# Optimization experiments

Measured on AMD Instinct MI355X. Metric: run time of the kernel, lower is better.

The kernel has to match this reference:

```python
"""Hybrid chunk-causal streaming encoder trunk (DEPTH layers) with parallel gated token mixers.

Each layer:
  xn = RMSNorm(x)
  [aq|ak|av|mq|mk|mv|mo|i|f|ga|gm] = xn @ w_in   (single combined input projection)
  A = chunked band attention (own chunk + 8 previous chunks) with learned per-head
      clipped relative-position bias                      -> (B, S, 512)
  M = mLSTM matrix memory (exp input gate, sigmoid forget gate, running-max stabiliser),
      chunkwise-parallel form, causal short conv on q/k, headwise RMSNorm, sigmoid output gate
                                                          -> (B, S, 512)
  y = sigmoid(ga) * (A @ w_att_proj) + sigmoid(gm) * (M @ w_mlstm_proj)
  x = x + y @ w_out
  x = x + relu(RMSNorm(x) @ w_up)^2 @ w_down
Final RMSNorm.
Input x: (BATCH, SEQ, D_MODEL) float32; output: (BATCH, SEQ, D_MODEL).
"""
import math
import jax, jax.numpy as jnp
from jax import lax

D_MODEL = 1024
BATCH = 4
SEQ = 4096
DEPTH = 2

CHUNK = 64
NORM_EPS = 1e-6
ATT_HEADS = 8
ATT_HEAD_DIM = 64
ATT_WIDTH = ATT_HEADS * ATT_HEAD_DIM
LEFT_CHUNKS = 8
BAND_CHUNKS = LEFT_CHUNKS + 1
MAX_REL_DIST = 256
N_REL = 2 * MAX_REL_DIST + 1
MLSTM_HEADS = 4
MLSTM_HEAD_DIM = 128
MLSTM_WIDTH = MLSTM_HEADS * MLSTM_HEAD_DIM
CONV_WIDTH = 4
D_FF = 4 * D_MODEL
IN_SIZES = (ATT_WIDTH, ATT_WIDTH, ATT_WIDTH,
            MLSTM_WIDTH, MLSTM_WIDTH, MLSTM_WIDTH, MLSTM_WIDTH,
            MLSTM_HEADS, MLSTM_HEADS,
            D_MODEL, D_MODEL)
D_IN = 3 * ATT_WIDTH + 4 * MLSTM_WIDTH + 2 * MLSTM_HEADS + 2 * D_MODEL


def rms_norm(x, g):
    xf = x.astype(jnp.float32)
    y = xf * lax.rsqrt(jnp.mean(xf * xf, axis=-1, keepdims=True) + NORM_EPS)
    return (y * g.astype(jnp.float32)).astype(x.dtype)


def causal_depthwise_conv(x, w, bias):
    c = x.shape[-1]
    out = lax.conv_general_dilated(
        x, w[:, None, :].astype(x.dtype), window_strides=(1,),
        padding=[(CONV_WIDTH - 1, 0)], dimension_numbers=('NWC', 'WIO', 'NWC'),
        feature_group_count=c)
    return out + bias.astype(x.dtype)


def chunk_band_attention(q, k, v, rel_bias):
    b, s, h, d = q.shape
    nc = s // CHUNK
    f32 = jnp.float32
    qc = q.astype(f32).reshape(b, nc, CHUNK, h, d)
    pad = ((0, 0), (LEFT_CHUNKS, 0), (0, 0), (0, 0), (0, 0))
    kp = jnp.pad(k.astype(f32).reshape(b, nc, CHUNK, h, d), pad)
    vp = jnp.pad(v.astype(f32).reshape(b, nc, CHUNK, h, d), pad)
    kband = jnp.concatenate([kp[:, j:j + nc] for j in range(BAND_CHUNKS)], axis=2)
    vband = jnp.concatenate([vp[:, j:j + nc] for j in range(BAND_CHUNKS)], axis=2)
    scores = jnp.einsum('bclhd,bckhd->bchlk', qc, kband) * (1.0 / math.sqrt(d))
    t_idx = jnp.arange(CHUNK)[:, None]
    kb_idx = jnp.arange(BAND_CHUNKS * CHUNK)[None, :]
    rel = t_idx - kb_idx + LEFT_CHUNKS * CHUNK
    rel_idx = jnp.clip(rel, -MAX_REL_DIST, MAX_REL_DIST) + MAX_REL_DIST
    bias = rel_bias.astype(f32)[:, rel_idx]
    key_chunk = jnp.arange(nc)[:, None] - LEFT_CHUNKS + kb_idx // CHUNK
    valid = key_chunk >= 0
    scores = scores + bias[None, None]
    scores = jnp.where(valid[None, :, None, None, :], scores, -1e30)
    p = jax.nn.softmax(scores, axis=-1)
    out = jnp.einsum('bchlk,bckhd->bclhd', p, vband)
    return out.reshape(b, s, h * d).astype(q.dtype)


def mlstm_chunkwise(q, k, v, i_pre, f_pre):
    b, s, h, d = q.shape
    nc = s // CHUNK
    L = CHUNK
    f32 = jnp.float32
    q = q.astype(f32).reshape(b, nc, L, h, d)
    k = k.astype(f32).reshape(b, nc, L, h, d) * (1.0 / math.sqrt(d))
    v = v.astype(f32).reshape(b, nc, L, h, d)
    ig = i_pre.astype(f32).reshape(b, nc, L, h)
    logf = jax.nn.log_sigmoid(f_pre.astype(f32)).reshape(b, nc, L, h)
    bcum = jnp.cumsum(logf, axis=2)
    b_last = bcum[:, :, -1]
    a = b_last[:, :, None] - bcum + ig
    m_loc = jnp.max(a, axis=2)
    w = jnp.exp(a - m_loc[:, :, None])
    c_loc = jnp.einsum('bclh,bclhv,bclhk->bchvk', w, v, k)
    n_loc = jnp.einsum('bclh,bclhk->bchk', w, k)

    def step(carry, xs):
        c_prev, n_prev, m_prev = carry
        c_l, n_l, m_l, bl = xs
        m_new = jnp.maximum(bl + m_prev, m_l)
        s_prev = jnp.exp(bl + m_prev - m_new)
        s_loc = jnp.exp(m_l - m_new)
        c_new = s_prev[..., None, None] * c_prev + s_loc[..., None, None] * c_l
        n_new = s_prev[..., None] * n_prev + s_loc[..., None] * n_l
        return (c_new, n_new, m_new), (c_prev, n_prev, m_prev)

    init = (jnp.zeros((b, h, d, d), f32), jnp.zeros((b, h, d), f32), jnp.zeros((b, h), f32))
    xs = (jnp.moveaxis(c_loc, 1, 0), jnp.moveaxis(n_loc, 1, 0),
          jnp.moveaxis(m_loc, 1, 0), jnp.moveaxis(b_last, 1, 0))
    _, (c_st, n_st, m_st) = lax.scan(step, init, xs)
    c_st = jnp.moveaxis(c_st, 0, 1)
    n_st = jnp.moveaxis(n_st, 0, 1)
    m_st = jnp.moveaxis(m_st, 0, 1)

    g = bcum + m_st[:, :, None]
    dmat = bcum[:, :, :, None, :] - bcum[:, :, None, :, :] + ig[:, :, None, :, :]
    causal = jnp.tril(jnp.ones((L, L), dtype=bool))
    dmat = jnp.where(causal[None, None, :, :, None], dmat, -jnp.inf)
    m_t = jnp.maximum(g, jnp.max(dmat, axis=3))
    dw = jnp.exp(dmat - m_t[:, :, :, None, :])
    qk = jnp.einsum('bcthd,bcshd->bctsh', q, k) * dw
    inter = jnp.exp(g - m_t)
    num = (inter[..., None] * jnp.einsum('bchvk,bcthk->bcthv', c_st, q)
           + jnp.einsum('bctsh,bcshv->bcthv', qk, v))
    den = inter * jnp.einsum('bchk,bcthk->bcth', n_st, q) + jnp.sum(qk, axis=3)
    hout = num / jnp.maximum(jnp.abs(den), jnp.exp(-m_t))[..., None]
    return hout.reshape(b, s, h * d)


def hybrid_layer(x, mix_norm_g, w_in, conv_w, conv_b, b_igate, b_fgate, rel_bias,
                 mh_norm_g, w_att_proj, w_mlstm_proj, w_out, ffn_norm_g, w_up, w_down):
    bsz, s, _ = x.shape
    xn = rms_norm(x, mix_norm_g)
    proj = xn @ w_in
    points = []
    acc = 0
    for size in IN_SIZES[:-1]:
        acc += size
        points.append(acc)
    aq, ak, av, mq, mk, mv, mo, ipre, fpre, ga, gm = jnp.split(proj, points, axis=-1)

    att = chunk_band_attention(
        aq.reshape(bsz, s, ATT_HEADS, ATT_HEAD_DIM),
        ak.reshape(bsz, s, ATT_HEADS, ATT_HEAD_DIM),
        av.reshape(bsz, s, ATT_HEADS, ATT_HEAD_DIM), rel_bias)

    mqk = jax.nn.silu(causal_depthwise_conv(jnp.concatenate([mq, mk], axis=-1), conv_w, conv_b))
    mq_c, mk_c = jnp.split(mqk, [MLSTM_WIDTH], axis=-1)
    hm = mlstm_chunkwise(
        mq_c.reshape(bsz, s, MLSTM_HEADS, MLSTM_HEAD_DIM),
        mk_c.reshape(bsz, s, MLSTM_HEADS, MLSTM_HEAD_DIM),
        mv.reshape(bsz, s, MLSTM_HEADS, MLSTM_HEAD_DIM),
        ipre + b_igate, fpre + b_fgate)
    hm = rms_norm(hm.reshape(bsz, s, MLSTM_HEADS, MLSTM_HEAD_DIM),
                  mh_norm_g.reshape(MLSTM_HEADS, MLSTM_HEAD_DIM)).reshape(bsz, s, MLSTM_WIDTH)
    mlstm_out = (jax.nn.sigmoid(mo.astype(jnp.float32)) * hm).astype(x.dtype)

    y = jax.nn.sigmoid(ga) * (att @ w_att_proj) + jax.nn.sigmoid(gm) * (mlstm_out @ w_mlstm_proj)
    x = x + y @ w_out

    hn = rms_norm(x, ffn_norm_g)
    x = x + jnp.square(jax.nn.relu(hn @ w_up)) @ w_down
    return x


def setup_inputs(seed: int = 0) -> dict:
    key = jax.random.key(seed)
    ks = jax.random.split(key, 16)
    f32 = jnp.float32
    nrm = lambda k, shape, scale: jax.random.normal(k, shape, f32) * scale
    return {
        "x": nrm(ks[0], (BATCH, SEQ, D_MODEL), 1.0),
        "mix_norm_g": 1.0 + nrm(ks[1], (DEPTH, D_MODEL), 0.02),
        "w_in": nrm(ks[2], (DEPTH, D_MODEL, D_IN), D_MODEL ** -0.5),
        "conv_w": nrm(ks[3], (DEPTH, CONV_WIDTH, 2 * MLSTM_WIDTH), CONV_WIDTH ** -0.5),
        "conv_b": nrm(ks[4], (DEPTH, 2 * MLSTM_WIDTH), 0.01),
        "b_igate": nrm(ks[5], (DEPTH, MLSTM_HEADS), 0.1),
        "b_fgate": 3.0 + 3.0 * jax.random.uniform(ks[6], (DEPTH, MLSTM_HEADS), f32),
        "rel_bias": nrm(ks[7], (DEPTH, ATT_HEADS, N_REL), 0.2),
        "mh_norm_g": 1.0 + nrm(ks[8], (DEPTH, MLSTM_WIDTH), 0.02),
        "w_att_proj": nrm(ks[9], (DEPTH, ATT_WIDTH, D_MODEL), ATT_WIDTH ** -0.5),
        "w_mlstm_proj": nrm(ks[10], (DEPTH, MLSTM_WIDTH, D_MODEL), MLSTM_WIDTH ** -0.5),
        "w_out": nrm(ks[11], (DEPTH, D_MODEL, D_MODEL), D_MODEL ** -0.5),
        "ffn_norm_g": 1.0 + nrm(ks[12], (DEPTH, D_MODEL), 0.02),
        "w_up": nrm(ks[13], (DEPTH, D_MODEL, D_FF), D_MODEL ** -0.5),
        "w_down": nrm(ks[14], (DEPTH, D_FF, D_MODEL), D_FF ** -0.5),
        "final_norm_g": 1.0 + nrm(ks[15], (D_MODEL,), 0.02),
    }


def reference(x, mix_norm_g, w_in, conv_w, conv_b, b_igate, b_fgate, rel_bias, mh_norm_g,
              w_att_proj, w_mlstm_proj, w_out, ffn_norm_g, w_up, w_down, final_norm_g):
    for l in range(DEPTH):
        x = hybrid_layer(x, mix_norm_g[l], w_in[l], conv_w[l], conv_b[l], b_igate[l], b_fgate[l],
                         rel_bias[l], mh_norm_g[l], w_att_proj[l], w_mlstm_proj[l], w_out[l],
                         ffn_norm_g[l], w_up[l], w_down[l])
    return rms_norm(x, final_norm_g)
```

## Files before the change

kernel.hip:

```cpp
#include <hip/hip_runtime.h>
#include <cstdio>
#include <cstdint>

namespace pg8 {
#define PG8_LAS __attribute__((address_space(3)))
typedef unsigned short bf16_t;
typedef short bf16x8 __attribute__((ext_vector_type(8)));
typedef float f32x4 __attribute__((ext_vector_type(4)));
typedef unsigned u32x4 __attribute__((ext_vector_type(4)));
constexpr int BM = 256, BK = 64, HALF = 128, HTB = HALF * BK * 2  , STAGE_BYTES = 8 * HTB, NXCD = 8, WGM = 8;

__host__ __device__ __forceinline__ int lds_byte(int r, int c) { const int st = (r >> 4) * 2 + (c >> 5), rr = r & 15, cc = c & 31, ob = rr * 64 + cc * 2; return st * 1024 + (ob ^ (((ob >> 9) & 1) << 5)); }
__host__ __device__ __forceinline__ void stage_rc(int b, int& R, int& C) { const int st = b / 1024, sb = b % 1024, swz = sb ^ (((sb >> 9) & 1) << 5); R = (st >> 1) * 16 + swz / 64; C = (st & 1) * 32 + (swz % 64) / 2; }
__host__ __device__ __forceinline__ int perm32(int rho) { const int n = rho >> 4, i = rho & 15; return 8 * (i >> 2) + 4 * n + (i & 3); }

struct Unit { int pm, pn; };
struct Gemm { const bf16_t* A; const bf16_t* Bt; int M, N, K; };

struct StaticOrder {
    int nM, nN, nwg, G, c;
    __host__ __device__ void init(int M, int N, int G_, int c_) { nM = M / BM; nN = N / BM; nwg = nM * nN; G = G_; c = c_; }
    __host__ __device__ bool next(int i, Unit& u) const {
        const long L = (long)i * G + c; if (L >= nwg) return false;
        int wgid = (int)L; { const int q = nwg / NXCD, r = nwg % NXCD, xcd = wgid % NXCD, off = wgid / NXCD; wgid = (xcd < r ? xcd * (q + 1) : r * (q + 1) + (xcd - r) * q) + off; }
        const int nig = WGM * nN, gid = wgid / nig, fm = gid * WGM, gsz = (nM - fm) < WGM ? (nM - fm) : WGM;
        u.pm = fm + ((wgid % nig) % gsz); u.pn = (wgid % nig) / gsz; return true;
    }
    __device__ __forceinline__ void a_ready(const Unit&) const {}
    __device__ __forceinline__ void done(const Unit&) const {}
};

__device__ __forceinline__ unsigned cvt_pk_bf16(float lo, float hi) { unsigned r; asm volatile("v_cvt_pk_bf16_f32 %0, %1, %2" : "=v"(r) : "v"(lo), "v"(hi)); return r; }
__device__ __forceinline__ float bflo(unsigned w) { return __uint_as_float(w << 16); }
__device__ __forceinline__ float bfhi(unsigned w) { return __uint_as_float(w & 0xffff0000u); }
__device__ __forceinline__ float rstd_of(float ss) { return rsqrtf(ss * (1.0f / 1024.0f) + 1e-6f); }
__device__ __forceinline__ float sigm(float x) { return 1.0f / (1.0f + __expf(-x)); }
typedef unsigned u32x2 __attribute__((ext_vector_type(2)));

template <int mode> struct EpiAny {
    static constexpr bool PERM = true, AFTER_DRAIN = false;
    bf16_t* O; int ldc; const bf16_t* Z; const float* ssq_in; const float* base; float* outf; float* ssq_out; bf16_t* O2; int ldc2, split; int dry;
    __device__ __forceinline__ void operator()(const f32x4 (&acc)[2][2][4][2], const Unit& u, int wr, int wc, int fr, int fq) const {
        const int row0 = u.pm * BM + wr * 64 + fr, col0 = u.pn * BM + wc * 32 + 8 * fq;
#ifdef PROBE_REPEAT
        if (dry) { asm volatile("" :: "v"(acc[0][0][0][0][0]), "v"(acc[1][1][3][1][3])); return; }
#endif
        if (mode == 6) {
            float rs[2][8];
#pragma unroll
            for (int bj = 0; bj < 2; ++bj) { const f32x4 s0 = *(const f32x4*)(ssq_in + col0 + bj * HALF), s1 = *(const f32x4*)(ssq_in + col0 + bj * HALF + 4);
#pragma unroll
                for (int e = 0; e < 4; ++e) { rs[bj][e] = rstd_of(s0[e]); rs[bj][4 + e] = rstd_of(s1[e]); } }
#pragma unroll
            for (int ai = 0; ai < 2; ++ai)
#pragma unroll
                for (int m = 0; m < 4; ++m) {
                    const int row = row0 + ai * HALF + m * 16; bf16_t* rowp = O + (size_t)row * ldc + col0;
#pragma unroll
                    for (int bj = 0; bj < 2; ++bj) {
                        const f32x4 v0 = acc[ai][bj][m][0], v1 = acc[ai][bj][m][1];
                        u32x4 w; w.x = cvt_pk_bf16(v0[0] * rs[bj][0], v0[1] * rs[bj][1]); w.y = cvt_pk_bf16(v0[2] * rs[bj][2], v0[3] * rs[bj][3]);
                        w.z = cvt_pk_bf16(v1[0] * rs[bj][4], v1[1] * rs[bj][5]); w.w = cvt_pk_bf16(v1[2] * rs[bj][6], v1[3] * rs[bj][7]);
                        *(u32x4*)(rowp + bj * HALF) = w;
                    }
                }
        } else if (mode <= 1) {
            bf16_t* ob = O; int ld = ldc, cc = col0;
            if (mode == 0 && u.pn * BM >= split) { ob = O2; ld = ldc2; cc = col0 - split; }
#pragma unroll
            for (int ai = 0; ai < 2; ++ai)
#pragma unroll
                for (int m = 0; m < 4; ++m) {
                    const int row = row0 + ai * HALF + m * 16; const float rs = rstd_of(ssq_in[row]);
                    bf16_t* rowp = ob + (size_t)row * ld + cc;
#pragma unroll
                    for (int bj = 0; bj < 2; ++bj) {
                        f32x4 v0 = acc[ai][bj][m][0] * rs, v1 = acc[ai][bj][m][1] * rs;
                        if (mode == 1) {
#pragma unroll
                            for (int e = 0; e < 4; ++e) { const float a = fmaxf(v0[e], 0.f), b = fmaxf(v1[e], 0.f); v0[e] = a * a; v1[e] = b * b; }
                        }
                        u32x4 w; w.x = cvt_pk_bf16(v0[0], v0[1]); w.y = cvt_pk_bf16(v0[2], v0[3]); w.z = cvt_pk_bf16(v1[0], v1[1]); w.w = cvt_pk_bf16(v1[2], v1[3]);
                        *(u32x4*)(rowp + bj * HALF) = w;
                    }
                }
        } else if (mode == 2) {
#pragma unroll
            for (int ai = 0; ai < 2; ++ai)
#pragma unroll
// ... 137 lines not shown
            PG8_BAR; PG8_WAIT_L(0); PG8_MMA(1, 0, At, B0); PG8_BAR; PG8_SCHED;
            PG8_STAGE(PG8_SB(0, 1), b2 + hstep, voffB);
            PG8_WAIT_V(6); PG8_BAR; PG8_MMA(1, 1, At, B1); PG8_BAR;
            PG8_LDB(B0, 1, 0); PG8_SCHED; PG8_LDA(At, 1, 0); PG8_STAGE(PG8_SA(0, 1), a2 + hstep, voffA);
            PG8_WAIT_L(8); PG8_BAR; PG8_WAIT_L(0); PG8_MMA(0, 0, At, B0); PG8_BAR; PG8_SCHED;
            PG8_LDB(B1, 1, 1); PG8_STAGE(PG8_SB(1, 0), b3, voffB);
            PG8_BAR; PG8_WAIT_L(0); PG8_MMA(0, 1, At, B1); PG8_BAR;
            PG8_LDA(At, 1, 1); PG8_STAGE(PG8_SA(1, 0), a3, voffA);
            PG8_BAR; PG8_WAIT_L(0); PG8_MMA(1, 0, At, B0); PG8_BAR; PG8_SCHED;
            PG8_STAGE(PG8_SB(1, 1), b3 + hstep, voffB);
            PG8_WAIT_V(6); PG8_BAR; PG8_MMA(1, 1, At, B1); PG8_BAR;
            }
        }
        if constexpr (ALIGN_EPI) { if (wr == 0) PG8_BAR; }
        if constexpr (!Epi::AFTER_DRAIN) { E(acc, cur, wr, wc, fr, fq); S.done(cur); }
        if (!has_next) break;
#pragma unroll
        for (int a = 0; a < 2; ++a)
#pragma unroll
            for (int b = 0; b < 2; ++b)
#pragma unroll
                for (int m = 0; m < 4; ++m)
#pragma unroll
                    for (int n = 0; n < 2; ++n) acc[a][b][m][n] = (f32x4){0.f, 0.f, 0.f, 0.f};
        cur = nxt; cA = nA; cB = nB; ++ui;
        if constexpr (ALIGN_EPI) { if (wr == 1) PG8_BAR; }
    }
    PG8_WAIT_V(0);
    if constexpr (!ALIGN_EPI) { if (wr == 0) PG8_BAR; }
    PG8_BAR;
    if constexpr (Epi::AFTER_DRAIN) { E.fused(acc, cur, wr, wc, fr, fq, lds, wid, lane); S.done(cur); }
#undef PG8_SA
#undef PG8_SB
#undef PG8_STAGE
#undef PG8_LDA
#undef PG8_LDB
#undef PG8_MMA
#undef PG8_WAIT_V
#undef PG8_WAIT_L
#undef PG8_BAR
#undef PG8_SCHED
}
}
#define GAS __attribute__((address_space(1)))
#define LAS __attribute__((address_space(3)))
typedef unsigned short bf16;
typedef unsigned v4u __attribute__((ext_vector_type(4)));
typedef float f32x4 __attribute__((ext_vector_type(4)));
#define LDS_WAIT() asm volatile("s_waitcnt lgkmcnt(0)" ::: "memory")

#ifndef FAST_ATTN
#define FAST_ATTN 1
#endif
#ifndef FAST_LOCAL
#define FAST_LOCAL 1
#endif
#ifndef FAST_OUT
#define FAST_OUT 1
#endif
#ifndef MK_ONE_LAUNCH
#define MK_ONE_LAUNCH 1
#endif

constexpr int M = 16384, DM = 1024, SEQ = 4096, NCHK = 64, CHK = 64, DFF = 4096, DIN_SRC = 5640;
constexpr int LD1 = 1024, LD2 = 1536, N2_MQ = 0, N2_MO = 512, N2_MK = 1024, T_MK = 0, T_AV = 512, T_MV = 1024;
constexpr int NUNIT = 1024;
constexpr float EPS = 1e-6f;

constexpr size_t MiB = 1u << 20;
constexpr size_t WS_CTL = 0, CTL_ZERO_BYTES = 1 * MiB;
constexpr size_t WS_SSQ = 1 * MiB;
constexpr size_t WS_WG = 1 * MiB + 320 * 1024;
constexpr size_t WS_GATES = 1 * MiB + 512 * 1024;
constexpr size_t WS_NLOC = 2 * MiB;
constexpr size_t WS_MLOC = 2 * MiB + 512 * 1024;
constexpr size_t WS_BLAST = WS_MLOC + 4096, WS_MST = WS_BLAST + 4096;
constexpr size_t WS_W = 3 * MiB;
constexpr size_t W_IN = 0, W_A = (size_t)5632 * 1024, W_M = W_A + 512 * 1024, W_O = W_M + 512 * 1024, W_UP = W_O + 1024 * 1024, W_DN = W_UP + (size_t)4096 * 1024, W_END = W_DN + (size_t)4096 * 1024;
static_assert(WS_W + W_END * 2 <= 34 * MiB, "weights");
constexpr size_t WS_XB = 34 * MiB;
constexpr size_t WS_N1 = 66 * MiB;
constexpr size_t WS_N2 = 98 * MiB;
constexpr size_t WS_T = 146 * MiB;
constexpr size_t WS_MOUT = 146 * MiB;
constexpr size_t WS_Y = 162 * MiB;
constexpr size_t WS_Z = 66 * MiB;
constexpr size_t WS_ATT = 194 * MiB;
constexpr size_t WS_CLOC = 210 * MiB;
constexpr size_t WS_H = 66 * MiB;
constexpr size_t WS_END = 242 * MiB;

constexpr int RING_BYTES = 131072, LDSCTL_OFF = RING_BYTES, MISC_OFF = LDSCTL_OFF + 320, LDS_BYTES = 147456;
constexpr int CW_BAR = 4096;

__device__ __forceinline__ unsigned f2bf(float f) { unsigned u = __builtin_bit_cast(unsigned, f); return (u + 0x7fffu + ((u >> 16) & 1u)) >> 16; }
__device__ __forceinline__ unsigned pk2(float lo, float hi) { return f2bf(lo) | (f2bf(hi) << 16); }
__device__ __forceinline__ float bf2f(bf16 v) { return __uint_as_float(((unsigned)v) << 16); }
__device__ __forceinline__ float blo(unsigned w) { return __uint_as_float(w << 16); }
__device__ __forceinline__ float bhi(unsigned w) { return __uint_as_float(w & 0xffff0000u); }
__device__ __forceinline__ float sigmf(float x) { return 1.0f / (1.0f + __expf(-x)); }
__device__ __forceinline__ float wave_sum(float v) {
#pragma unroll
    for (int o = 1; o < 64; o <<= 1) v += __shfl_xor(v, o);
    return v;
}

__device__ __forceinline__ int win_src_col(int n0) {
    if (n0 >= 3584) return n0 + 8;
    const int blk = n0 >> 9; const int st = blk == 0 ? 0 : blk == 1 ? 512 : blk == 2 ? 1536 : blk == 3 ? 3072 : blk == 4 ? 2048 : blk == 5 ? 1024 : 2560;
    return st + (n0 & 511);
}
__device__ __forceinline__ void transpose_item(const float* W, int ldw, int is_win, const float* g, bf16* WT, int K, int nblk, LAS float* scr, int item, int lane) {
    const int kb = item / nblk, nb = item % nblk, k0 = 64 * kb, n0 = 32 * nb, sc0 = is_win ? win_src_col(n0) : n0;
    float tv[32];
#pragma unroll
    for (int i = 0; i < 32; ++i) { const int kk = 2 * i + (lane >> 5); tv[i] = W[(size_t)(k0 + kk) * ldw + sc0 + (lane & 31)]; }
#pragma unroll
    for (int i = 0; i < 32; ++i) { const int kk = 2 * i + (lane >> 5); const float gv = g ? g[k0 + kk] : 1.0f; scr[kk * 33 + (lane & 31)] = tv[i] * gv; }
    LDS_WAIT(); asm volatile("" ::: "memory");
    const int c = lane & 7;
#pragma unroll
    for (int j = 0; j < 4; ++j) { const int n = (lane >> 3) + 8 * j; const LAS float* s = scr + (8 * c) * 33 + n;
        v4u o; o.x = pk2(s[0 * 33], s[1 * 33]); o.y = pk2(s[2 * 33], s[3 * 33]); o.z = pk2(s[4 * 33], s[5 * 33]); o.w = pk2(s[6 * 33], s[7 * 33]);
        *(v4u*)(WT + (size_t)(n0 + n) * K + k0 + 8 * c) = o; }
    LDS_WAIT(); asm volatile("" ::: "memory");
}

__device__ __forceinline__ f32x4 ld_bf4(const bf16* p) { const unsigned long long w = *(const unsigned long long*)p; return (f32x4){blo((unsigned)w), bhi((unsigned)w), blo((unsigned)(w >> 32)), bhi((unsigned)(w >> 32))}; }
__device__ __forceinline__ void gates_phase(const float* x, const bf16* xbf, int layer, const float* wg, const float* bi, const float* bf_, float* gates, LAS float* ldsf, int bid, int tid) {
    constexpr int XP = 132, WP = 1028;
    LAS float* WS = ldsf; LAS float* XS = ldsf + 8 * WP;
    for (int i = tid; i < 8 * 256; i += 512) { const int g = i >> 8, k4 = i & 255; *(LAS f32x4*)(WS + g * WP + 4 * k4) = *(const f32x4*)(wg + g * 1024 + 4 * k4); }
    const int lr = tid >> 5, lc = tid & 31, row = tid >> 3, gate = tid & 7, lane = tid & 63;
    for (int rb = bid; rb < M / 64; rb += 256) {
        const float* xb0 = x + (size_t)rb * 64 * DM; const bf16* xh0 = xbf + (size_t)rb * 64 * DM;
#define GLOAD(i, kc_) (layer == 0 ? *(const f32x4*)(xb0 + (size_t)(lr + 16 * (i)) * DM + (kc_) * 128 + 4 * lc) : ld_bf4(xh0 + (size_t)(lr + 16 * (i)) * DM + (kc_) * 128 + 4 * lc))
        f32x4 pre[4];
#pragma unroll
        for (int i = 0; i < 4; ++i) pre[i] = GLOAD(i, 0);
        float acc = 0.f, ss = 0.f;
        for (int kc = 0; kc < 8; ++kc) {
            __syncthreads();
#pragma unroll
            for (int i = 0; i < 4; ++i) *(LAS f32x4*)(XS + (lr + 16 * i) * XP + 4 * lc) = pre[i];
            if (kc + 1 < 8) {
#pragma unroll
                for (int i = 0; i < 4; ++i) pre[i] = GLOAD(i, kc + 1);
            }
            __syncthreads();
            const LAS float* xr = XS + row * XP; const LAS float* wr = WS + gate * WP + kc * 128;
#pragma unroll 8
            for (int k4 = 0; k4 < 32; ++k4) { const f32x4 xv = *(const LAS f32x4*)(xr + 4 * k4), wv = *(const LAS f32x4*)(wr + 4 * k4);
                acc += (xv.x * wv.x + xv.y * wv.y) + (xv.z * wv.z + xv.w * wv.w); ss += (xv.x * xv.x + xv.y * xv.y) + (xv.z * xv.z + xv.w * xv.w); }
// ... 118 lines not shown
                float ps = 0.f;
#pragma unroll
                for (int i = 0; i < 16; ++i) { sv[i] = __builtin_amdgcn_exp2f(sv[i] - mnew); ps += sv[i]; }
                lrun[qb] = lrun[qb] * alpha + ps;
#pragma unroll
                for (int db = 0; db < 2; ++db)
#pragma unroll
                    for (int i = 0; i < 16; ++i) o[qb][db][i] *= alpha;
                bf16x8_t pf[2];
#pragma unroll
                for (int s2 = 0; s2 < 2; ++s2) { v4u w; w.x = cvtpk(sv[8 * s2 + 0], sv[8 * s2 + 1]); w.y = cvtpk(sv[8 * s2 + 2], sv[8 * s2 + 3]); w.z = cvtpk(sv[8 * s2 + 4], sv[8 * s2 + 5]); w.w = cvtpk(sv[8 * s2 + 6], sv[8 * s2 + 7]);
                    pf[s2] = __builtin_bit_cast(bf16x8_t, w); }
#pragma unroll
                for (int db = 0; db < 2; ++db)
#pragma unroll
                    for (int s2 = 0; s2 < 2; ++s2) o[qb][db] = __builtin_amdgcn_mfma_f32_32x32x16_bf16(vf[db][s2], pf[s2], o[qb][db], 0, 0, 0);
            }
#pragma unroll
            for (int s = 0; s < 4; ++s) kf[s] = kn[s];
#pragma unroll
            for (int db = 0; db < 2; ++db)
#pragma unroll
                for (int s2 = 0; s2 < 2; ++s2) vf[db][s2] = vn[db][s2];
        }
#pragma unroll
        for (int qb = 0; qb < 2; ++qb) {
            const float lt = lrun[qb] + __shfl_xor(lrun[qb], 32), inv = 1.0f / lt;
            bf16* op = att + (tq0 + qb * 32 + r32) * 512 + h * 64 + 4 * hi;
#pragma unroll
            for (int db = 0; db < 2; ++db)
#pragma unroll
                for (int g4 = 0; g4 < 4; ++g4) { unsigned long long w = (unsigned long long)cvtpk(o[qb][db][4 * g4 + 0] * inv, o[qb][db][4 * g4 + 1] * inv) | ((unsigned long long)cvtpk(o[qb][db][4 * g4 + 2] * inv, o[qb][db][4 * g4 + 3] * inv) << 32);
                    *(unsigned long long*)(op + db * 32 + 8 * g4) = w; }
        }
    }
}

__device__ __forceinline__ float wave_max(float v) {
#pragma unroll
    for (int o = 1; o < 64; o <<= 1) v = fmaxf(v, __shfl_xor(v, o));
    return v;
}
__device__ __forceinline__ float scan_add(float v, int lane) {
#pragma unroll
    for (int o = 1; o < 64; o <<= 1) { const float t = __shfl_up(v, o); if (lane >= o) v += t; }
    return v;
}
__device__ __forceinline__ float scan_max(float v, int lane) {
#pragma unroll
    for (int o = 1; o < 64; o <<= 1) { const float t = __shfl_up(v, o); if (lane >= o) v = fmaxf(v, t); }
    return v;
}
__device__ __forceinline__ bf16x8_t pack8(const float* v) { v4u w; w.x = cvtpk(v[0], v[1]); w.y = cvtpk(v[2], v[3]); w.z = cvtpk(v[4], v[5]); w.w = cvtpk(v[6], v[7]); return __builtin_bit_cast(bf16x8_t, w); }

__device__ __forceinline__ void mlstm_local_mfma(const bf16* tT, const float* gates, const float* cw, const float* cb, bf16* cloc, float* nloc, float* mloc, float* blast, LAS float* ldsf, int bid, int G, int wave, int lane) {
    LAS float* wsm = ldsf + wave * 64;
    const int r32 = lane & 31, hi = lane >> 5;
    for (int task = bid * 8 + wave; task < 2 * NUNIT; task += G * 8) {
        const int unit = task >> 1, kh = task & 1, b = unit >> 8, c = (unit >> 2) & 63, h = unit & 3; const size_t tok0 = (size_t)b * SEQ + c * CHK;
        const float lf = gates[(tok0 + lane) * 8 + 4 + h], ig = gates[(tok0 + lane) * 8 + h];
        const float cum = scan_add(lf, lane), bl = __shfl(cum, 63), a = bl - cum + ig, mxa = wave_max(a);
        wsm[lane] = __expf(a - mxa);
        LDS_WAIT();
        if (kh == 0 && lane == 0) { mloc[unit] = mxa; blast[unit] = bl; }
        f32x16_t acc[2][4];
#pragma unroll
        for (int kb2 = 0; kb2 < 2; ++kb2)
#pragma unroll
            for (int vb = 0; vb < 4; ++vb)
#pragma unroll
                for (int i = 0; i < 16; ++i) acc[kb2][vb][i] = 0.f;
        float nsum[2] = {0.f, 0.f};
        float cwr[2][4], cbr[2];
#pragma unroll
        for (int kb2 = 0; kb2 < 2; ++kb2) { const int ch = 512 + h * 128 + kh * 64 + kb2 * 32 + r32; cbr[kb2] = cb[ch];
#pragma unroll
            for (int j = 0; j < 4; ++j) cwr[kb2][j] = cw[j * 1024 + ch]; }
#pragma unroll
        for (int s = 0; s < 4; ++s) {
            const int l0 = 16 * s + 8 * hi;
            float wv[8];
            { const f32x4 w0 = *(const LAS f32x4*)(wsm + l0), w1 = *(const LAS f32x4*)(wsm + l0 + 4); wv[0] = w0.x; wv[1] = w0.y; wv[2] = w0.z; wv[3] = w0.w; wv[4] = w1.x; wv[5] = w1.y; wv[6] = w1.z; wv[7] = w1.w; }
            bf16x8_t af[2];
#pragma unroll
            for (int kb2 = 0; kb2 < 2; ++kb2) {
                const bf16* rp = tT + (size_t)(T_MK + h * 128 + kh * 64 + kb2 * 32 + r32) * M + tok0 + l0;
                const v4u cur = *(const v4u*)rp; unsigned long long prev = *(const unsigned long long*)(rp - 4);
                if (c == 0 && l0 == 0) prev = 0ull;
                float x[11];
                x[0] = bhi((unsigned)prev); x[1] = blo((unsigned)(prev >> 32)); x[2] = bhi((unsigned)(prev >> 32));
                x[3] = blo(cur.x); x[4] = bhi(cur.x); x[5] = blo(cur.y); x[6] = bhi(cur.y); x[7] = blo(cur.z); x[8] = bhi(cur.z); x[9] = blo(cur.w); x[10] = bhi(cur.w);
                float kv[8];
#pragma unroll
                for (int j = 0; j < 8; ++j) { const float av = cbr[kb2] + cwr[kb2][0] * x[j] + cwr[kb2][1] * x[j + 1] + cwr[kb2][2] * x[j + 2] + cwr[kb2][3] * x[j + 3];
                    const float kw = av * sigmf(av) * 0.08838834764831845f * wv[j]; kv[j] = kw; nsum[kb2] += kw; }
                af[kb2] = pack8(kv);
            }
#pragma unroll
            for (int vb = 0; vb < 4; ++vb) {
                const bf16x8_t vfr = *(const bf16x8_t*)(tT + (size_t)(T_MV + h * 128 + vb * 32 + r32) * M + tok0 + l0);
#pragma unroll
                for (int kb2 = 0; kb2 < 2; ++kb2) acc[kb2][vb] = __builtin_amdgcn_mfma_f32_32x32x16_bf16(af[kb2], vfr, acc[kb2][vb], 0, 0, 0);
            }
        }
#pragma unroll
        for (int kb2 = 0; kb2 < 2; ++kb2) { const float ns = nsum[kb2] + __shfl_xor(nsum[kb2], 32); if (hi == 0) nloc[unit * 128 + kh * 64 + kb2 * 32 + r32] = ns; }
// ... 250 lines not shown
    unsigned sum, cnt, mine, sp = 0u;
    for (;;) {
        sum = 0u; cnt = 0u; mine = 0u;
#pragma unroll
        for (unsigned j = 0; j < 16; ++j) { const unsigned c = xb_ld(&bar[XB_XCNT(j)]); sum += c; cnt += (c > 0u) ? 1u : 0u; mine = (j == x) ? c : mine; }
        if (sum == G) break;
        __builtin_amdgcn_s_sleep(1);
        if ((++sp & 255u) == 0u) { if (xb_ld(&bar[XB_TMO])) break; if (sp > XB_SPIN_CAP) { atomicAdd(&bar[XB_TMO], 1u); break; } }
    }
    nloc = mine > 0u ? mine : 1u; nx = cnt > 0u ? cnt : 1u;
}

__device__ __forceinline__ void xcd_barrier(const XcdBarrier& b) {
    asm volatile("s_waitcnt vmcnt(0)" ::: "memory");
    __syncthreads();
    if (threadIdx.x == 0) {
        unsigned* bar = b.bar;
        __builtin_amdgcn_s_waitcnt(0);
        unsigned nloc = b.st[0], nx = b.st[1];
        if (nloc == 0u) { xcd_barrier_complete(bar, b.x, nloc, nx); b.st[0] = nloc; b.st[1] = nx; }
        const unsigned old = xb_add(&bar[XB_XSUB(b.x)], 1u);
        const unsigned gen = old / nloc;
        if (old + 1u == (gen + 1u) * nloc) {
            __builtin_amdgcn_fence(__ATOMIC_RELEASE, "agent");
            asm volatile("s_waitcnt vmcnt(0)" ::: "memory");
            const unsigned og = xb_add(&bar[XB_TOP], 1u);
            const unsigned tg = og / nx;
            if (og + 1u == (tg + 1u) * nx) xb_add(&bar[XB_TOPGEN], 1u);
            else XB_SPIN(xb_ld(&bar[XB_TOPGEN]) == tg, bar);
            __builtin_amdgcn_fence(__ATOMIC_ACQUIRE, "agent");
            xb_add(&bar[XB_XGEN(b.x)], 1u);
            asm volatile("s_waitcnt vmcnt(0)" ::: "memory");
        } else {
            XB_SPIN(xb_ld(&bar[XB_XGEN(b.x)]) == gen, bar);
            __builtin_amdgcn_fence(__ATOMIC_ACQUIRE, "agent");
            asm volatile("s_waitcnt vmcnt(0)" ::: "memory");
        }
    }
    __syncthreads();
}
constexpr int N_STEPS = 27, STEP_PRO1 = 13, STEP_FIN = 26, KPL = 13;
enum { K_PRO = 100, K_FIN = 101, K_A = 0, K_A2 = 1, K_B = 2, K_C = 3, K_D = 4, K_E1 = 5, K_E2 = 6, K_E3 = 7, K_E4 = 8, K_F = 9, K_G = 10, K_H = 11 };
struct Args { const float* in[16]; float* out; unsigned char* ws; int ph_lo, ph_hi; };

enum { SEL_ALL = 0, SEL_PRO = 1, SEL_FIN = 2, SEL_B = 3, SEL_C = 4, SEL_D = 5, SEL_GEMM = 6, SEL_GATES = 7 };
template <int SEL> __global__ void __launch_bounds__(512, 2) mk_fwd(Args args) {
    extern __shared__ __attribute__((aligned(16))) unsigned char lds[];
    constexpr int G = 256; const int bid = blockIdx.x;
    {
        LAS unsigned char* ldsl0 = (LAS unsigned char*)lds;
        for (int u = threadIdx.x; u < (LDS_BYTES - LDSCTL_OFF) / 4; u += 512) ((LAS unsigned*)(ldsl0 + LDSCTL_OFF))[u] = 0u;
        __syncthreads();
    }
    XcdBarrier bar; bar.bar = (unsigned*)(args.ws + WS_CTL) + CW_BAR; bar.x = 0; bar.st = nullptr;
    if (MK_ONE_LAUNCH) bar = xcd_barrier_post((unsigned*)(args.ws + WS_CTL) + CW_BAR, (volatile LAS unsigned*)((LAS unsigned char*)lds + MISC_OFF) + 8);

    int prep = 0;
    for (int step = args.ph_lo; step < args.ph_hi;) {
        int tid = threadIdx.x; asm volatile("" : "+v"(tid));
        const int lane = tid & 63, wave = __builtin_amdgcn_readfirstlane(tid >> 6), gw = bid * 8 + wave, NGW = G * 8;
        unsigned char* ws = args.ws; asm volatile("" : "+s"(ws));
        int zi = 0; asm volatile("" : "+s"(zi));
#define INP(k) (args.in[(k) + zi])
        LAS unsigned char* ldsl = (LAS unsigned char*)lds;
        const float* x_in = INP(0); float* xout = args.out; asm volatile("" : "+s"(xout));
        float* ssq = (float*)(ws + WS_SSQ); float* wg = (float*)(ws + WS_WG); float* gates = (float*)(ws + WS_GATES);
        float* nloc = (float*)(ws + WS_NLOC); float* mloc = (float*)(ws + WS_MLOC); float* blast = (float*)(ws + WS_BLAST); float* mst = (float*)(ws + WS_MST);
        bf16* Wb = (bf16*)(ws + WS_W); bf16* xb = (bf16*)(ws + WS_XB); bf16* n1 = (bf16*)(ws + WS_N1); bf16* n2 = (bf16*)(ws + WS_N2); bf16* tT = (bf16*)(ws + WS_T); bf16* att = (bf16*)(ws + WS_ATT);
        bf16* cloc = (bf16*)(ws + WS_CLOC); bf16* mout = (bf16*)(ws + WS_MOUT); bf16* Yb = (bf16*)(ws + WS_Y); bf16* Zb = (bf16*)(ws + WS_Z); bf16* Hb = (bf16*)(ws + WS_H);
        const int layer = step >= STEP_PRO1 ? 1 : 0;
        const int kind = (step == 0 || step == STEP_PRO1) ? K_PRO : (step == STEP_FIN ? K_FIN : (step - 1) % KPL);
        float* ssqA = ssq + (size_t)(2 * layer) * M; float* ssqF = ssq + (size_t)(2 * layer + 1) * M; float* ssqN = ssq + (size_t)(2 * layer + 2) * M;

        if ((SEL == SEL_ALL || SEL == SEL_PRO) && kind == K_PRO) {
            LAS float* scr = (LAS float*)(ldsl + wave * 16384);
            const float* w_in = INP(2) + (size_t)layer * DM * DIN_SRC; const float* g_mix = INP(1) + layer * DM;
            const float* w_a = INP(9) + (size_t)layer * 512 * DM; const float* w_m = INP(10) + (size_t)layer * 512 * DM;
            const float* w_o = INP(11) + (size_t)layer * DM * DM; const float* g_ffn = INP(12) + layer * DM;
            const float* w_up = INP(13) + (size_t)layer * DM * DFF; const float* w_dn = INP(14) + (size_t)layer * DFF * DM;
            constexpr int I_IN = 16 * 176, I_A = 8 * 32, I_M = 8 * 32, I_O = 16 * 32, I_UP = 16 * 128, I_DN = 64 * 32, NITEMS = I_IN + I_A + I_M + I_O + I_UP + I_DN;
            for (int it = gw; it < NITEMS; it += NGW) {
                int r = it;
                if (r < I_IN) { transpose_item(w_in, DIN_SRC, 1, g_mix, Wb + W_IN, 1024, 176, scr, r, lane); continue; } r -= I_IN;
                if (r < I_A) { transpose_item(w_a, DM, 0, nullptr, Wb + W_A, 512, 32, scr, r, lane); continue; } r -= I_A;
                if (r < I_M) { transpose_item(w_m, DM, 0, nullptr, Wb + W_M, 512, 32, scr, r, lane); continue; } r -= I_M;
                if (r < I_O) { transpose_item(w_o, DM, 0, nullptr, Wb + W_O, 1024, 32, scr, r, lane); continue; } r -= I_O;
                if (r < I_UP) { transpose_item(w_up, DFF, 0, g_ffn, Wb + W_UP, 1024, 128, scr, r, lane); continue; } r -= I_UP;
                transpose_item(w_dn, DM, 0, nullptr, Wb + W_DN, 4096, 32, scr, r, lane);
            }
            for (int i = bid * 512 + tid; i < 8 * 1024; i += G * 512) { const int j = i >> 10, k = i & 1023; wg[i] = g_mix[k] * w_in[(size_t)k * DIN_SRC + 3584 + j]; }
            if (layer == 0) {
                for (int i = bid * 512 + tid; i < 4 * M; i += G * 512) ssq[M + i] = 0.f;
                for (int m = gw; m < M; m += NGW) {
                    const f32x4* xr = (const f32x4*)(x_in + (size_t)m * DM) + lane; f32x4 v[4]; float s = 0.f;
#pragma unroll
                    for (int j = 0; j < 4; ++j) { v[j] = xr[64 * j]; s += (v[j].x * v[j].x + v[j].y * v[j].y) + (v[j].z * v[j].z + v[j].w * v[j].w); }
                    s = wave_sum(s); if (lane == 0) ssq[m] = s;
                    unsigned long long* o8 = (unsigned long long*)(xb + (size_t)m * DM) + lane;
#pragma unroll
                    for (int j = 0; j < 4; ++j) o8[64 * j] = (unsigned long long)pk2(v[j].x, v[j].y) | ((unsigned long long)pk2(v[j].z, v[j].w) << 32);
                }
            }
        } else if ((SEL == SEL_ALL || SEL == SEL_FIN) && kind == K_FIN) {
            const float* gf = INP(15);
            for (int m = gw; m < M; m += NGW) {
                const float rs = rsqrtf(ssqN[m] * (1.0f / 1024.0f) + EPS);
                f32x4* xr = (f32x4*)(xout + (size_t)m * DM) + lane; const f32x4* gr = (const f32x4*)gf + lane;
#pragma unroll
                for (int j = 0; j < 4; ++j) { const f32x4 v = xr[64 * j], g = gr[64 * j]; xr[64 * j] = v * rs * g; }
            }
        } else if ((SEL == SEL_ALL || SEL == SEL_B) && kind == K_B) {
#if FAST_ATTN
            attn_mfma(n1, tT, INP(7) + (size_t)layer * 8 * 513, att, (LAS float*)ldsl, bid, G, wave, lane);
            __syncthreads();
#else
            attn_naive(n1, tT, INP(7) + (size_t)layer * 8 * 513, att, bid, G, wave, lane);
#endif
#if FAST_LOCAL
            mlstm_local_mfma(tT, gates, INP(3) + (size_t)layer * 4096, INP(4) + (size_t)layer * 1024, cloc, nloc, mloc, blast, (LAS float*)ldsl, bid, G, wave, lane);
#else
            mlstm_local_naive(n2, tT, gates, INP(3) + (size_t)layer * 4096, INP(4) + (size_t)layer * 1024, cloc, nloc, mloc, blast, (float*)lds, bid, G, tid);
#endif
        } else if ((SEL == SEL_ALL || SEL == SEL_C) && kind == K_C) {
            mlstm_scan(cloc, nloc, mloc, blast, mst, bid, G, tid, prep);
#if FAST_OUT
            conv_prepass(n2, INP(3) + (size_t)layer * 4096, INP(4) + (size_t)layer * 1024, n1, bid, G, tid);
#endif
        } else if ((SEL == SEL_ALL || SEL == SEL_D) && kind == K_D) {
#if FAST_OUT
            mlstm_out_mfma(n1, n2, tT, gates, cloc, nloc, mst, INP(8) + (size_t)layer * 512, mout, (LAS float*)ldsl, bid, G, wave, lane);
#else
            mlstm_out_naive(n2, tT, gates, INP(3) + (size_t)layer * 4096, INP(4) + (size_t)layer * 1024, cloc, nloc, mst, INP(8) + (size_t)layer * 512, mout, (float*)lds, bid, G, tid);
#endif
        } else if ((SEL == SEL_ALL || SEL == SEL_GEMM) && kind <= K_H && kind != K_A2) {
#ifndef GATES_ON
#define GATES_ON 1
#endif
#ifdef GEMM_ONLY
#define GEMM_ON(k) ((k) == GEMM_ONLY)
#else
#define GEMM_ON(k) true
#endif
            pg8::StaticOrder S;
#define RUN_GEMM_X(MODE, MR_, CU_, A_, BT_, N_, K_, O_, LDC_, Z_, SSQI_, BASE_, OUTF_, SSQO_, O2_, LDC2_, SPLIT_) do { pg8::Gemm g; g.A = (A_); g.Bt = (BT_); g.M = (MR_); g.N = (N_); g.K = (K_); \
                pg8::EpiAny<MODE> E; E.O = (O_); E.ldc = (LDC_); E.Z = (Z_); E.ssq_in = (SSQI_); E.base = (BASE_); E.outf = (OUTF_); E.ssq_out = (SSQO_); E.O2 = (O2_); E.ldc2 = (LDC2_); E.split = (SPLIT_); E.dry = prep; \
                S.init((MR_), (N_), G, (CU_)); pg8::gemm_phase<pg8::EpiAny<MODE>, pg8::StaticOrder, true, true>(ldsl, g, S, E); } while (0)
#define RUN_GEMM(MODE, A_, BT_, N_, K_, O_, LDC_, Z_, SSQI_, BASE_, OUTF_, SSQO_) RUN_GEMM_X(MODE, M, bid, A_, BT_, N_, K_, O_, LDC_, Z_, SSQI_, BASE_, OUTF_, SSQO_, nullptr, 0, 0)
            if (GEMM_ON(K_A) && kind == K_A) {
                RUN_GEMM_X(0, M, bid, xb, Wb + W_IN, 2560, 1024, n1, LD1, nullptr, ssqA, nullptr, nullptr, nullptr, n2, LD2, 1024);
                RUN_GEMM_X(6, 1536, (bid + G / 2) % G, Wb + W_IN + (size_t)2048 * 1024, xb, M, 1024, tT, M, nullptr, ssqA, nullptr, nullptr, nullptr, nullptr, 0, 0);
            }
            else if (GEMM_ON(K_E1) && kind == K_E1) RUN_GEMM(2, att, Wb + W_A, 1024, 512, Yb, 1024, nullptr, nullptr, nullptr, nullptr, nullptr);
            else if (GEMM_ON(K_E2) && kind == K_E2) RUN_GEMM(3, xb, Wb + W_IN + (size_t)3584 * 1024, 1024, 1024, Yb, 1024, nullptr, ssqA, nullptr, nullptr, nullptr);
            else if (GEMM_ON(K_E3) && kind == K_E3) RUN_GEMM(2, mout, Wb + W_M, 1024, 512, Zb, 1024, nullptr, nullptr, nullptr, nullptr, nullptr);
            else if (GEMM_ON(K_E4) && kind == K_E4) RUN_GEMM(4, xb, Wb + W_IN + (size_t)4608 * 1024, 1024, 1024, Yb, 1024, Zb, ssqA, nullptr, nullptr, nullptr);
            else if (GEMM_ON(K_F) && kind == K_F) { if (layer == 0) RUN_GEMM(5, Yb, Wb + W_O, 1024, 1024, xb, 1024, nullptr, nullptr, x_in, nullptr, ssqF);
                                                  else RUN_GEMM(7, Yb, Wb + W_O, 1024, 1024, xb, 1024, nullptr, nullptr, nullptr, nullptr, ssqF); }
            else if (GEMM_ON(K_G) && kind == K_G)  RUN_GEMM(1, xb, Wb + W_UP, 4096, 1024, Hb, DFF, nullptr, ssqF, nullptr, nullptr, nullptr);
            else if (GEMM_ON(K_H)) { if (layer == 0) RUN_GEMM(7, Hb, Wb + W_DN, 1024, 4096, xb, 1024, nullptr, nullptr, nullptr, nullptr, ssqN);
                                     else RUN_GEMM(8, Hb, Wb + W_DN, 1024, 4096, xb, 1024, nullptr, nullptr, nullptr, xout, ssqN); }
        } else if ((SEL == SEL_ALL || SEL == SEL_GATES) && kind == K_A2) {
            gates_phase(x_in, xb, layer, wg, INP(5) + layer * 4, INP(6) + layer * 4, gates, (LAS float*)ldsl, bid, tid);
        }
        const bool seam = !(kind == K_A || kind == K_E1 || kind == K_E2 || kind == K_E3);
        if (seam && step + 1 < args.ph_hi) { if (MK_ONE_LAUNCH) xcd_barrier(bar); }
#ifdef PROBE_BAR
        if (step == 3) { for (int pb = 0; pb < PROBE_BAR; ++pb) xcd_barrier(bar); }
#endif
#ifdef PROBE_REPEAT
        if ((PROBE_REPEAT_COND) && prep + 1 < PROBE_REPEAT) { ++prep; } else { prep = 0; ++step; }
#else
        ++step;
#endif
    }
}

extern "C" void kernel_launch(void* const* d_in, const int* in_sizes, int n_in, void* d_out, int out_size, void* d_ws, size_t ws_size, hipStream_t stream) {
    static int grid = 0;
    if (grid == 0) {
        if (n_in != 16 || in_sizes[0] != M * DM || out_size != M * DM || ws_size < WS_END) { fprintf(stderr, "kernel_launch: unexpected shapes (n_in %d, in0 %d, out %d, ws %zu)\n", n_in, n_in > 0 ? in_sizes[0] : -1, out_size, ws_size); grid = -1; return; }
        int dev = 0, cus = 0;
        if (hipGetDevice(&dev) != hipSuccess || hipDeviceGetAttribute(&cus, hipDeviceAttributeMultiprocessorCount, dev) != hipSuccess) { grid = -1; return; }
        bool ok = true;
#if MK_ONE_LAUNCH
        ok &= hipFuncSetAttribute((const void*)mk_fwd<SEL_ALL>, hipFuncAttributeMaxDynamicSharedMemorySize, LDS_BYTES) == hipSuccess;
#endif
#if !MK_ONE_LAUNCH
        ok &= hipFuncSetAttribute((const void*)mk_fwd<SEL_PRO>, hipFuncAttributeMaxDynamicSharedMemorySize, LDS_BYTES) == hipSuccess;
        ok &= hipFuncSetAttribute((const void*)mk_fwd<SEL_FIN>, hipFuncAttributeMaxDynamicSharedMemorySize, LDS_BYTES) == hipSuccess;
        ok &= hipFuncSetAttribute((const void*)mk_fwd<SEL_B>, hipFuncAttributeMaxDynamicSharedMemorySize, LDS_BYTES) == hipSuccess;
        ok &= hipFuncSetAttribute((const void*)mk_fwd<SEL_C>, hipFuncAttributeMaxDynamicSharedMemorySize, LDS_BYTES) == hipSuccess;
        ok &= hipFuncSetAttribute((const void*)mk_fwd<SEL_D>, hipFuncAttributeMaxDynamicSharedMemorySize, LDS_BYTES) == hipSuccess;
        ok &= hipFuncSetAttribute((const void*)mk_fwd<SEL_GATES>, hipFuncAttributeMaxDynamicSharedMemorySize, LDS_BYTES) == hipSuccess;
        ok &= hipFuncSetAttribute((const void*)mk_fwd<SEL_GEMM>, hipFuncAttributeMaxDynamicSharedMemorySize, LDS_BYTES) == hipSuccess;
#endif
        if (!ok) { fprintf(stderr, "kernel_launch: hipFuncSetAttribute failed\n"); grid = -1; return; }
        (void)hipGetLastError();
        if (cus < 256) { fprintf(stderr, "kernel_launch: needs 256 CUs, device has %d\n", cus); grid = -1; return; }
        grid = 256;
    }
    if (grid < 0) return;
    if (hipMemsetAsync((char*)d_ws + WS_CTL, 0, CTL_ZERO_BYTES, stream) != hipSuccess) return;
    Args a{};
    for (int i = 0; i < 16; ++i) a.in[i] = (const float*)d_in[i];
    a.out = (float*)d_out; a.ws = (unsigned char*)d_ws;
#if MK_ONE_LAUNCH
    {
        a.ph_lo = 0; a.ph_hi = N_STEPS;
        hipLaunchKernelGGL(mk_fwd<SEL_ALL>, dim3(grid), dim3(512), LDS_BYTES, stream, a);
    }
#else
    {
        int s = 0;
        while (s < N_STEPS) {
            int e = s + 1;
            const int k = (s == 0 || s == STEP_PRO1 || s == STEP_FIN) ? -1 : (s - 1) % KPL;
            if (k == K_E1) e = s + 4;
            a.ph_lo = s; a.ph_hi = e;
            if (k == -1 && s != STEP_FIN) hipLaunchKernelGGL(mk_fwd<SEL_PRO>, dim3(grid), dim3(512), LDS_BYTES, stream, a);
            else if (k == -1) hipLaunchKernelGGL(mk_fwd<SEL_FIN>, dim3(grid), dim3(512), LDS_BYTES, stream, a);
// ... 11 lines not shown
```

Baseline: 1.581 ms.

## Stage attention K/V tiles through swizzled LDS with register prefetch in band attention

Adds a new band-attention kernel, enabled by default, that stages each 32-key block of K and V into a per-wave XOR-swizzled LDS buffer. The next block is prefetched from global memory into registers while the current one is processed, and the relative-position bias is precomputed into a per-wave LDS table. This aims to hide global load latency and replace strided fragment loads with coalesced stores plus conflict-free LDS reads. It also swaps the sigmoid divide for a hardware reciprocal and rebuilds the grid barrier state at each use, which may cost a little register pressure and sigmoid precision.

```diff
diff --git a/kernel.hip b/kernel.hip
--- a/kernel.hip
+++ b/kernel.hip
@@ -34,7 +34,7 @@
 __device__ __forceinline__ float bflo(unsigned w) { return __uint_as_float(w << 16); }
 __device__ __forceinline__ float bfhi(unsigned w) { return __uint_as_float(w & 0xffff0000u); }
 __device__ __forceinline__ float rstd_of(float ss) { return rsqrtf(ss * (1.0f / 1024.0f) + 1e-6f); }
-__device__ __forceinline__ float sigm(float x) { return 1.0f / (1.0f + __expf(-x)); }
+__device__ __forceinline__ float sigm(float x) { return __builtin_amdgcn_rcpf(1.0f + __expf(-x)); }
 typedef unsigned u32x2 __attribute__((ext_vector_type(2)));
 
 template <int mode> struct EpiAny {
@@ -278,6 +278,9 @@
 #ifndef FAST_ATTN
 #define FAST_ATTN 1
 #endif
+#ifndef ATTN_LDS
+#define ATTN_LDS 1
+#endif
 #ifndef FAST_LOCAL
 #define FAST_LOCAL 1
 #endif
@@ -324,7 +327,7 @@
 __device__ __forceinline__ float bf2f(bf16 v) { return __uint_as_float(((unsigned)v) << 16); }
 __device__ __forceinline__ float blo(unsigned w) { return __uint_as_float(w << 16); }
 __device__ __forceinline__ float bhi(unsigned w) { return __uint_as_float(w & 0xffff0000u); }
-__device__ __forceinline__ float sigmf(float x) { return 1.0f / (1.0f + __expf(-x)); }
+__device__ __forceinline__ float sigmf(float x) { return __builtin_amdgcn_rcpf(1.0f + __expf(-x)); }
 __device__ __forceinline__ float wave_sum(float v) {
 #pragma unroll
     for (int o = 1; o < 64; o <<= 1) v += __shfl_xor(v, o);
@@ -549,6 +552,109 @@
     return v;
 }
 __device__ __forceinline__ bf16x8_t pack8(const float* v) { v4u w; w.x = cvtpk(v[0], v[1]); w.y = cvtpk(v[2], v[3]); w.z = cvtpk(v[4], v[5]); w.w = cvtpk(v[6], v[7]); return __builtin_bit_cast(bf16x8_t, w); }
+
+__device__ __forceinline__ void attn_mfma_lds(const bf16* n1, const bf16* tT, const float* relb, bf16* att, LAS unsigned char* ldsb, int bid, int G, int wave, int lane) {
+    constexpr float LOG2E = 1.4426950408889634f, SC = 0.125f * LOG2E;
+    const int h = wave, r32 = lane & 31, hi = lane >> 5;
+    LAS float* ext = (LAS float*)(ldsb + RING_BYTES + 1024) + wave * 384;
+    for (int r = lane; r < 384; r += 64) { const int rel = r - 63; const int idx = (rel > 256 ? 256 : rel) + 256; ext[r] = relb[h * 513 + idx] * LOG2E; }
+    const float bconst = relb[h * 513 + 512] * LOG2E;
+    LAS unsigned char* KI = ldsb + wave * 8192; LAS unsigned char* VI = KI + 4096;
+    const int pir = (r32 & ~12) | ((r32 & 4) << 1) | ((r32 & 8) >> 1);
+    const int krow_s = lane >> 3, kch_s = lane & 7, vrow_s = lane >> 2, vch_s = lane & 3;
+    const int kwev = krow_s * 128 + ((kch_s ^ (krow_s >> 1)) << 4), kwod = krow_s * 128 + ((kch_s ^ (krow_s >> 1) ^ 4) << 4);
+    const int vw = vrow_s * 64 + ((vch_s ^ ((vrow_s >> 2) & 3)) << 4);
+    int koff[4], voff[2];
+#pragma unroll
+    for (int s = 0; s < 4; ++s) koff[s] = pir * 128 + (((4 * hi + s) ^ ((pir >> 1) & 7)) << 4);
+#pragma unroll
+    for (int s2 = 0; s2 < 2; ++s2) voff[s2] = r32 * 64 + (((2 * s2 + hi) ^ ((r32 >> 2) & 3)) << 4);
+    const bf16* kbase = n1 + (size_t)krow_s * LD1 + 512 + h * 64 + kch_s * 8;
+    const bf16* vbase = tT + (size_t)(T_AV + h * 64 + vrow_s) * M + vch_s * 8;
+    for (int unit = bid; unit < 256; unit += G) {
+        const int b = unit >> 6, c = unit & 63; const size_t tq0 = (size_t)b * SEQ + c * CHK;
+        bf16x8_t qf[2][4];
+#pragma unroll
+        for (int qb = 0; qb < 2; ++qb)
+#pragma unroll
+            for (int s = 0; s < 4; ++s) qf[qb][s] = *(const bf16x8_t*)(n1 + (tq0 + qb * 32 + r32) * LD1 + h * 64 + 32 * hi + 8 * s);
+        f32x16_t o[2][2];
+#pragma unroll
+        for (int qb = 0; qb < 2; ++qb)
+#pragma unroll
+            for (int db = 0; db < 2; ++db)
+#pragma unroll
+                for (int i = 0; i < 16; ++i) o[qb][db][i] = 0.f;
+        float mrun[2] = {-1e30f, -1e30f}, lrun[2] = {0.f, 0.f};
+        const int kb0 = (c >= 8 ? 0 : 8 - c) * 2;
+        const size_t kt00 = (size_t)b * SEQ + (size_t)(c - 8) * CHK;
+        v4u gk[4], gv[4];
+        { const size_t ktok = kt00 + (size_t)kb0 * 32;
+#pragma unroll
+          for (int i = 0; i < 4; ++i) { gk[i] = *(const v4u*)(kbase + (ktok + 8 * i) * LD1); gv[i] = *(const v4u*)(vbase + (size_t)(16 * i) * M + ktok); } }
+        for (int kbI = kb0; kbI < 18; ++kbI) {
+            const int j = kbI >> 1, kb = kbI & 1;
+#pragma unroll
+            for (int i = 0; i < 4; ++i) { *(LAS v4u*)(KI + ((i & 1) ? kwod : kwev) + 1024 * i) = gk[i]; *(LAS v4u*)(VI + vw + 1024 * i) = gv[i]; }
+            { const int nx = kbI + 1 < 18 ? kbI + 1 : 17; const size_t ktok = kt00 + (size_t)nx * 32;
+#pragma unroll
+              for (int i = 0; i < 4; ++i) { gk[i] = *(const v4u*)(kbase + (ktok + 8 * i) * LD1); gv[i] = *(const v4u*)(vbase + (size_t)(16 * i) * M + ktok); } }
+            bf16x8_t kf[4], vf[2][2];
+#pragma unroll
+            for (int s = 0; s < 4; ++s) kf[s] = *(const LAS bf16x8_t*)(KI + koff[s]);
+#pragma unroll
+            for (int db = 0; db < 2; ++db)
+#pragma unroll
+                for (int s2 = 0; s2 < 2; ++s2) vf[db][s2] = *(const LAS bf16x8_t*)(VI + db * 2048 + voff[s2]);
+#pragma unroll
+            for (int qb = 0; qb < 2; ++qb) {
+                f32x16_t sa;
+#pragma unroll
+                for (int i = 0; i < 16; ++i) sa[i] = 0.f;
+#pragma unroll
+                for (int s = 0; s < 4; ++s) sa = __builtin_amdgcn_mfma_f32_32x32x16_bf16(kf[s], qf[qb][s], sa, 0, 0, 0);
+                float sv[16];
+                if (j >= 4) {
+                    const int rbase = (qb * 32 + r32) - (kb * 32 + 8 * hi) + 64 * (8 - j) + 63;
+#pragma unroll
+                    for (int i = 0; i < 16; ++i) sv[i] = sa[i] * SC + ext[rbase - (i & 7) - 16 * (i >> 3)];
+                } else {
+#pragma unroll
+                    for (int i = 0; i < 16; ++i) sv[i] = sa[i] * SC + bconst;
+                }
+                float mx = sv[0];
+#pragma unroll
+                for (int i = 1; i < 16; ++i) mx = fmaxf(mx, sv[i]);
+                mx = fmaxf(mx, __shfl_xor(mx, 32));
+                const float mnew = fmaxf(mrun[qb], mx), alpha = __builtin_amdgcn_exp2f(mrun[qb] - mnew); mrun[qb] = mnew;
+                float ps = 0.f;
+#pragma unroll
+                for (int i = 0; i < 16; ++i) { sv[i] = __builtin_amdgcn_exp2f(sv[i] - mnew); ps += sv[i]; }
+                lrun[qb] = lrun[qb] * alpha + ps;
+#pragma unroll
+                for (int db = 0; db < 2; ++db)
+#pragma unroll
+                    for (int i = 0; i < 16; ++i) o[qb][db][i] *= alpha;
+                bf16x8_t pf[2] = {pack8(sv), pack8(sv + 8)};
+#pragma unroll
+                for (int db = 0; db < 2; ++db)
+#pragma unroll
+                    for (int s2 = 0; s2 < 2; ++s2) o[qb][db] = __builtin_amdgcn_mfma_f32_32x32x16_bf16(vf[db][s2], pf[s2], o[qb][db], 0, 0, 0);
+            }
+        }
+#pragma unroll
+        for (int qb = 0; qb < 2; ++qb) {
+            const float lt = lrun[qb] + __shfl_xor(lrun[qb], 32), inv = 1.0f / lt;
+            bf16* op = att + (tq0 + qb * 32 + r32) * 512 + h * 64 + 4 * hi;
+#pragma unroll
+            for (int db = 0; db < 2; ++db)
+#pragma unroll
+                for (int g4 = 0; g4 < 4; ++g4) { unsigned long long w = (unsigned long long)cvtpk(o[qb][db][4 * g4 + 0] * inv, o[qb][db][4 * g4 + 1] * inv) | ((unsigned long long)cvtpk(o[qb][db][4 * g4 + 2] * inv, o[qb][db][4 * g4 + 3] * inv) << 32);
+                    *(unsigned long long*)(op + db * 32 + 8 * g4) = w; }
+        }
+    }
+}
+
 
 __device__ __forceinline__ void mlstm_local_mfma(const bf16* tT, const float* gates, const float* cw, const float* cb, bf16* cloc, float* nloc, float* mloc, float* blast, LAS float* ldsf, int bid, int G, int wave, int lane) {
     LAS float* wsm = ldsf + wave * 64;
@@ -905,18 +1011,19 @@
         for (int u = threadIdx.x; u < (LDS_BYTES - LDSCTL_OFF) / 4; u += 512) ((LAS unsigned*)(ldsl0 + LDSCTL_OFF))[u] = 0u;
         __syncthreads();
     }
-    XcdBarrier bar; bar.bar = (unsigned*)(args.ws + WS_CTL) + CW_BAR; bar.x = 0; bar.st = nullptr;
-    if (MK_ONE_LAUNCH) bar = xcd_barrier_post((unsigned*)(args.ws + WS_CTL) + CW_BAR, (volatile LAS unsigned*)((LAS unsigned char*)lds + MISC_OFF) + 8);
+    if (MK_ONE_LAUNCH) (void)xcd_barrier_post((unsigned*)(args.ws + WS_CTL) + CW_BAR, (volatile LAS unsigned*)((LAS unsigned char*)lds + MISC_OFF) + 8);
+#define GRID_BARRIER() do { XcdBarrier bar_; bar_.bar = (unsigned*)(ws + WS_CTL) + CW_BAR; bar_.x = xb_xcc_id(); bar_.st = (volatile LAS unsigned*)((LAS unsigned char*)lds + MISC_OFF) + 8; xcd_barrier(bar_); } while (0)
 
     int prep = 0;
     for (int step = args.ph_lo; step < args.ph_hi;) {
         int tid = threadIdx.x; asm volatile("" : "+v"(tid));
         const int lane = tid & 63, wave = __builtin_amdgcn_readfirstlane(tid >> 6), gw = bid * 8 + wave, NGW = G * 8;
-        unsigned char* ws = args.ws; asm volatile("" : "+s"(ws));
+        size_t zo = 0; asm volatile("" : "+s"(zo));
+        unsigned char* ws = args.ws + zo;
         int zi = 0; asm volatile("" : "+s"(zi));
 #define INP(k) (args.in[(k) + zi])
         LAS unsigned char* ldsl = (LAS unsigned char*)lds;
-        const float* x_in = INP(0); float* xout = args.out; asm volatile("" : "+s"(xout));
+        const float* x_in = INP(0); float* xout = args.out + zo;
         float* ssq = (float*)(ws + WS_SSQ); float* wg = (float*)(ws + WS_WG); float* gates = (float*)(ws + WS_GATES);
         float* nloc = (float*)(ws + WS_NLOC); float* mloc = (float*)(ws + WS_MLOC); float* blast = (float*)(ws + WS_BLAST); float* mst = (float*)(ws + WS_MST);
         bf16* Wb = (bf16*)(ws + WS_W); bf16* xb = (bf16*)(ws + WS_XB); bf16* n1 = (bf16*)(ws + WS_N1); bf16* n2 = (bf16*)(ws + WS_N2); bf16* tT = (bf16*)(ws + WS_T); bf16* att = (bf16*)(ws + WS_ATT);
@@ -964,12 +1071,22 @@
             }
         } else if ((SEL == SEL_ALL || SEL == SEL_B) && kind == K_B) {
 #if FAST_ATTN
+#ifdef PROBE_SKIP_ATTN_REP
+            if (prep == 0)
+#endif
+#if ATTN_LDS
+            attn_mfma_lds(n1, tT, INP(7) + (size_t)layer * 8 * 513, att, ldsl, bid, G, wave, lane);
+#else
             attn_mfma(n1, tT, INP(7) + (size_t)layer * 8 * 513, att, (LAS float*)ldsl, bid, G, wave, lane);
+#endif
             __syncthreads();
 #else
             attn_naive(n1, tT, INP(7) + (size_t)layer * 8 * 513, att, bid, G, wave, lane);
 #endif
 #if FAST_LOCAL
+#ifdef PROBE_SKIP_LOCAL_REP
+            if (prep == 0)
+#endif
             mlstm_local_mfma(tT, gates, INP(3) + (size_t)layer * 4096, INP(4) + (size_t)layer * 1024, cloc, nloc, mloc, blast, (LAS float*)ldsl, bid, G, wave, lane);
 #else
             mlstm_local_naive(n2, tT, gates, INP(3) + (size_t)layer * 4096, INP(4) + (size_t)layer * 1024, cloc, nloc, mloc, blast, (float*)lds, bid, G, tid);
@@ -1016,9 +1133,9 @@
             gates_phase(x_in, xb, layer, wg, INP(5) + layer * 4, INP(6) + layer * 4, gates, (LAS float*)ldsl, bid, tid);
         }
         const bool seam = !(kind == K_A || kind == K_E1 || kind == K_E2 || kind == K_E3);
-        if (seam && step + 1 < args.ph_hi) { if (MK_ONE_LAUNCH) xcd_barrier(bar); }
+        if (seam && step + 1 < args.ph_hi) { if (MK_ONE_LAUNCH) GRID_BARRIER(); }
 #ifdef PROBE_BAR
-        if (step == 3) { for (int pb = 0; pb < PROBE_BAR; ++pb) xcd_barrier(bar); }
+        if (step == 3) { for (int pb = 0; pb < PROBE_BAR; ++pb) GRID_BARRIER(); }
 #endif
 #ifdef PROBE_REPEAT
         if ((PROBE_REPEAT_COND) && prep + 1 < PROBE_REPEAT) { ++prep; } else { prep = 0; ++step; }
```

Result: faster. 1.536 ms (-2.8%).
